# Optimization experiments

Hardware: AMD Instinct MI355X
Metric: run time of the kernel (lower is better)

Reference implementation:

```python
"""One streaming inference step of a hybrid chunk-causal encoder layer stack (DEPTH layers).

Each layer: RMSNorm -> ONE combined input projection whose columns are split into
  [diff-attention q (H x 2*D_QK) | k (H x 2*D_QK) | v (H x D_V) | short-conv gate B | short-conv gate C |
   short-conv input | branch gate a (D_MODEL) | branch gate b (D_MODEL)]
  branch A: differential attention (two softmax maps per head, learned lambda, per-head RMSNorm,
            T5 relative-position bias shared by all layers, block-causal chunk mask)
  branch B: short gated convolution  B * causal_dwconv3(C * x_in)
  each branch projected to D_MODEL, merged with per-channel sigmoid gates, one output projection,
  residual add; RMSNorm -> gated ConvFFN (causal depthwise width-3 conv between up-projection and
  activation) -> residual add. Final RMSNorm.

Inputs:
  x_prompt        (BATCH, SEQ, D_MODEL)          first SEQ frames of BATCH new streams (positions 0..SEQ-1)
  x_sample        (DEC_BATCH, DEC_SEQ, D_MODEL)  next frames of DEC_BATCH running streams (positions PAST_LEN..)
  cache_k         (DEPTH, DEC_BATCH, PAST_LEN, N_HEADS_A, 2*D_QK)  keys [k1|k2] of past frames
  cache_v         (DEPTH, DEC_BATCH, PAST_LEN, N_HEADS_A, D_V)     values of past frames
  state_conv_mix  (DEPTH, DEC_BATCH, CONV_W-1, WIDTH_B)            last conv-input rows (C * x_in)
  state_conv_ffn  (DEPTH, DEC_BATCH, FFN_CONV_W-1, 2*D_FF)         last up-projected rows
  weights (leading DEPTH axis except rel_bias and final_g).
Output tuple:
  (y_prompt (BATCH, SEQ, D_MODEL), y_sample (DEC_BATCH, DEC_SEQ, D_MODEL),
   k_prompt (DEPTH, BATCH, SEQ, N_HEADS_A, 2*D_QK), v_prompt (DEPTH, BATCH, SEQ, N_HEADS_A, D_V),
   conv_mix_prompt (DEPTH, BATCH, CONV_W-1, WIDTH_B), conv_ffn_prompt (DEPTH, BATCH, FFN_CONV_W-1, 2*D_FF),
   k_sample (DEPTH, DEC_BATCH, DEC_SEQ, N_HEADS_A, 2*D_QK), v_sample (DEPTH, DEC_BATCH, DEC_SEQ, N_HEADS_A, D_V),
   conv_mix_sample (DEPTH, DEC_BATCH, CONV_W-1, WIDTH_B), conv_ffn_sample (DEPTH, DEC_BATCH, FFN_CONV_W-1, 2*D_FF))
"""
import math
import jax, jax.numpy as jnp
from jax import lax

D_MODEL = 2048
BATCH = 4
SEQ = 4096
DEPTH = 1
DEC_BATCH = 16
DEC_SEQ = 64
PAST_LEN = 1024

CHUNK = 64
N_HEADS_A = 8
D_QK = 64
D_V = 2 * D_QK
WIDTH_A = N_HEADS_A * D_V
WIDTH_B = D_MODEL // 2
CONV_W = 3
D_FF = 5632
FFN_CONV_W = 3
N_BUCKETS = 32
MAX_DIST = 128
Q_BLOCK = 128
EPS = 1e-6
NEG_INF = -1e30
SPLIT_SIZES = (N_HEADS_A * 2 * D_QK, N_HEADS_A * 2 * D_QK, WIDTH_A, WIDTH_B, WIDTH_B, WIDTH_B, D_MODEL, D_MODEL)
IN_WIDTH = sum(SPLIT_SIZES)


def rms_norm(x, g):
    xf = x.astype(jnp.float32)
    y = xf * lax.rsqrt(jnp.mean(xf * xf, axis=-1, keepdims=True) + EPS)
    return (y * g.astype(jnp.float32)).astype(x.dtype)


def lambda_init_for(layer_idx):
    return 0.8 - 0.6 * math.exp(-0.3 * layer_idx)


def rel_bucket(rel):
    nb = N_BUCKETS // 2
    max_exact = nb // 2
    ret = jnp.where(rel > 0, nb, 0)
    n = jnp.abs(rel)
    large = max_exact + (jnp.log(jnp.maximum(n, 1).astype(jnp.float32) / max_exact)
                         / math.log(MAX_DIST / max_exact) * (nb - max_exact)).astype(jnp.int32)
    large = jnp.minimum(large, nb - 1)
    return ret + jnp.where(n < max_exact, n, large)


def position_bias(rel_bias, q_pos, k_pos):
    b = rel_bucket(k_pos[None, :] - q_pos[:, None])
    return jnp.transpose(rel_bias[b], (2, 0, 1)).astype(jnp.float32)


def diff_attn_core(q, k, v, q_pos, k_pos, rel_bias, lam):
    scale = D_QK ** -0.5
    q1, q2 = jnp.split(q, 2, axis=-1)
    k1, k2 = jnp.split(k, 2, axis=-1)
    bias = position_bias(rel_bias, q_pos, k_pos)
    mask = (k_pos[None, :] // CHUNK) <= (q_pos[:, None] // CHUNK)

    def probs(qa, ka):
        s = jnp.einsum('bqhd,bkhd->bhqk', qa, ka, preferred_element_type=jnp.float32) * scale + bias
        s = jnp.where(mask, s, NEG_INF)
        return jax.nn.softmax(s, axis=-1)

    a = probs(q1, k1) - lam * probs(q2, k2)
    return jnp.einsum('bhqk,bkhd->bqhd', a.astype(v.dtype), v)


def diff_attn_prompt(q, k, v, rel_bias, lam):
    B, S, H, _ = q.shape
    nblk = S // Q_BLOCK
    k_pos = jnp.arange(S)
    qb = q.reshape(B, nblk, Q_BLOCK, H, q.shape[-1]).swapaxes(0, 1)
    starts = jnp.arange(nblk) * Q_BLOCK

    def one(args):
        qi, s0 = args
        return diff_attn_core(qi, k, v, s0 + jnp.arange(Q_BLOCK), k_pos, rel_bias, lam)

    o = lax.map(one, (qb, starts))
    return o.swapaxes(0, 1).reshape(B, S, H, v.shape[-1])


def causal_dwconv(x, prev, w):
    T = x.shape[1]
    W = w.shape[0]
    xp = jnp.concatenate([prev.astype(x.dtype), x], axis=1)
    y = xp[:, 0:T] * w[0]
    for j in range(1, W):
        y = y + xp[:, j:j + T] * w[j]
    return y, xp[:, T:]


def split_cols(proj):
    out, off = [], 0
    for s in SPLIT_SIZES:
        out.append(proj[..., off:off + s])
        off += s
    return out


def trunk_layer(x, k_past, v_past, conv_prev, ffn_prev, rel_bias, lambda_init,
                norm1_g, w_in, lambda_q1, lambda_k1, lambda_q2, lambda_k2, subln_g,
                conv_w, w_proj_a, w_proj_b, w_o, norm2_g, w_up, ffn_conv_w, w_down):
    B, T, _ = x.shape
    xn = rms_norm(x, norm1_g)
    q, k, v, b_gate, c_gate, x_in, g_a, g_b = split_cols(xn @ w_in)
    q = q.reshape(B, T, N_HEADS_A, 2 * D_QK)
    k = k.reshape(B, T, N_HEADS_A, 2 * D_QK)
    v = v.reshape(B, T, N_HEADS_A, D_V)
    lam = (jnp.exp(jnp.sum(lambda_q1.astype(jnp.float32) * lambda_k1.astype(jnp.float32)))
           - jnp.exp(jnp.sum(lambda_q2.astype(jnp.float32) * lambda_k2.astype(jnp.float32)))
           + lambda_init)
    if k_past is None:
        o = diff_attn_prompt(q, k, v, rel_bias, lam)
    else:
        P = k_past.shape[1]
        keys = jnp.concatenate([k_past.astype(k.dtype), k], axis=1)
        vals = jnp.concatenate([v_past.astype(v.dtype), v], axis=1)
        o = diff_attn_core(q, keys, vals, P + jnp.arange(T), jnp.arange(P + T), rel_bias, lam)
    o = rms_norm(o, subln_g) * (1.0 - lambda_init)
    o = o.reshape(B, T, WIDTH_A)
    u = c_gate * x_in
    if conv_prev is None:
        conv_prev = jnp.zeros((B, CONV_W - 1, WIDTH_B), u.dtype)
    z, conv_state = causal_dwconv(u, conv_prev, conv_w)
    ob = b_gate * z
    merged = jax.nn.sigmoid(g_a) * (o @ w_proj_a) + jax.nn.sigmoid(g_b) * (ob @ w_proj_b)
    h = x + merged @ w_o
    hn = rms_norm(h, norm2_g)
    up = hn @ w_up
    if ffn_prev is None:
        ffn_prev = jnp.zeros((B, FFN_CONV_W - 1, 2 * D_FF), up.dtype)
    upc, ffn_state = causal_dwconv(up, ffn_prev, ffn_conv_w)
    gate, val = jnp.split(upc, 2, axis=-1)
    h = h + (jax.nn.silu(gate) * val) @ w_down
    return h, k, v, conv_state, ffn_state


def setup_inputs(seed: int = 0) -> dict:
    key = jax.random.key(seed)
    ks = jax.random.split(key, 24)
    f32 = jnp.float32
    nrm = lambda k, shp, s: jax.random.normal(k, shp, f32) * s
    return {
        "x_prompt": nrm(ks[0], (BATCH, SEQ, D_MODEL), 1.0),
        "x_sample": nrm(ks[1], (DEC_BATCH, DEC_SEQ, D_MODEL), 1.0),
        "cache_k": nrm(ks[2], (DEPTH, DEC_BATCH, PAST_LEN, N_HEADS_A, 2 * D_QK), 1.0),
        "cache_v": nrm(ks[3], (DEPTH, DEC_BATCH, PAST_LEN, N_HEADS_A, D_V), 1.0),
        "state_conv_mix": nrm(ks[4], (DEPTH, DEC_BATCH, CONV_W - 1, WIDTH_B), 1.0),
        "state_conv_ffn": nrm(ks[5], (DEPTH, DEC_BATCH, FFN_CONV_W - 1, 2 * D_FF), 1.0),
        "rel_bias": nrm(ks[6], (N_BUCKETS, N_HEADS_A), 0.5),
        "norm1_g": 1.0 + nrm(ks[7], (DEPTH, D_MODEL), 0.02),
        "w_in": nrm(ks[8], (DEPTH, D_MODEL, IN_WIDTH), D_MODEL ** -0.5),
        "lambda_q1": nrm(ks[9], (DEPTH, D_QK), 0.1),
        "lambda_k1": nrm(ks[10], (DEPTH, D_QK), 0.1),
        "lambda_q2": nrm(ks[11], (DEPTH, D_QK), 0.1),
        "lambda_k2": nrm(ks[12], (DEPTH, D_QK), 0.1),
        "subln_g": 1.0 + nrm(ks[13], (DEPTH, D_V), 0.02),
        "conv_w": nrm(ks[14], (DEPTH, CONV_W, WIDTH_B), CONV_W ** -0.5),
        "w_proj_a": nrm(ks[15], (DEPTH, WIDTH_A, D_MODEL), WIDTH_A ** -0.5),
        "w_proj_b": nrm(ks[16], (DEPTH, WIDTH_B, D_MODEL), WIDTH_B ** -0.5),
        "w_o": nrm(ks[17], (DEPTH, D_MODEL, D_MODEL), D_MODEL ** -0.5),
        "norm2_g": 1.0 + nrm(ks[18], (DEPTH, D_MODEL), 0.02),
        "w_up": nrm(ks[19], (DEPTH, D_MODEL, 2 * D_FF), D_MODEL ** -0.5),
        "ffn_conv_w": nrm(ks[20], (DEPTH, FFN_CONV_W, 2 * D_FF), FFN_CONV_W ** -0.5),
        "w_down": nrm(ks[21], (DEPTH, D_FF, D_MODEL), D_FF ** -0.5),
        "final_g": 1.0 + nrm(ks[22], (D_MODEL,), 0.02),
    }


def reference(x_prompt, x_sample, cache_k, cache_v, state_conv_mix, state_conv_ffn, rel_bias,
              norm1_g, w_in, lambda_q1, lambda_k1, lambda_q2, lambda_k2, subln_g, conv_w,
              w_proj_a, w_proj_b, w_o, norm2_g, w_up, ffn_conv_w, w_down, final_g):
    hp, hs = x_prompt, x_sample
    kp_l, vp_l, cmp_l, cfp_l = [], [], [], []
    ks_l, vs_l, cms_l, cfs_l = [], [], [], []
    for d in range(DEPTH):
        lp = (norm1_g[d], w_in[d], lambda_q1[d], lambda_k1[d], lambda_q2[d], lambda_k2[d], subln_g[d],
              conv_w[d], w_proj_a[d], w_proj_b[d], w_o[d], norm2_g[d], w_up[d], ffn_conv_w[d], w_down[d])
        li = lambda_init_for(d)
        hp, kp, vp, cmp_, cfp = trunk_layer(hp, None, None, None, None, rel_bias, li, *lp)
        hs, ks_, vs_, cms, cfs = trunk_layer(hs, cache_k[d], cache_v[d], state_conv_mix[d],
                                             state_conv_ffn[d], rel_bias, li, *lp)
        kp_l.append(kp); vp_l.append(vp); cmp_l.append(cmp_); cfp_l.append(cfp)
        ks_l.append(ks_); vs_l.append(vs_); cms_l.append(cms); cfs_l.append(cfs)
    y_prompt = rms_norm(hp, final_g)
    y_sample = rms_norm(hs, final_g)
    return (y_prompt, y_sample,
            jnp.stack(kp_l), jnp.stack(vp_l), jnp.stack(cmp_l), jnp.stack(cfp_l),
            jnp.stack(ks_l), jnp.stack(vs_l), jnp.stack(cms_l), jnp.stack(cfs_l))
```

## Files before the change

### kernel.hip

```cpp
#include <hip/hip_runtime.h>
#include <hip/hip_cooperative_groups.h>
#include <cstdio>
#include <cstdint>
namespace cg = cooperative_groups;

#ifndef PROBE_DUP
#define PROBE_DUP 0
#endif
#ifndef MK_MULTI
#define MK_MULTI 0
#endif

#define LAS __attribute__((address_space(3)))
typedef unsigned short bf16_t;
typedef short bf16x8 __attribute__((ext_vector_type(8)));
typedef float f32x4 __attribute__((ext_vector_type(4)));
typedef float f32x16 __attribute__((ext_vector_type(16)));
typedef unsigned u32x4 __attribute__((ext_vector_type(4)));
typedef unsigned u32x2 __attribute__((ext_vector_type(2)));
typedef float f32x2_t __attribute__((ext_vector_type(2)));
typedef __bf16 bf16x2_t __attribute__((ext_vector_type(2)));

constexpr int DM = 2048, NBATCH = 4, SEQ = 4096, DBATCH = 16, DSEQ = 64, PAST = 1024;
constexpr int MP = NBATCH * SEQ, MS = DBATCH * DSEQ, MTOT = MP + MS;
// ... 178 lines not shown
    f32x4 acc[2][2][4][2];
#pragma unroll
    for (int m = 0; m < 4; ++m)
#pragma unroll
        for (int n = 0; n < 2; ++n) acc[0][0][m][n] = (f32x4){0.f, 0.f, 0.f, 0.f};
#define QSTAGE(r, kt) do { _Pragma("unroll") for (int _i = 0; _i < 2; ++_i) { \
        __builtin_amdgcn_global_load_lds((const unsigned*)(cA + (size_t)(kt) * (BK * 2) + voffA[_i]), (LAS unsigned*)(lds + (r) * HTB + ldsw + _i * 8192), 16, 0, 0); \
        __builtin_amdgcn_global_load_lds((const unsigned*)(cB + (size_t)(kt) * (BK * 2) + voffB[_i]), (LAS unsigned*)(lds + (4 + (r)) * HTB + ldsw + _i * 8192), 16, 0, 0); } } while (0)
    for (int part = 0; part < Epi::NPART; ++part) {
        QSTAGE(0, 0); QSTAGE(1, 1); QSTAGE(2, 2);
        for (int t = 0; t < nt; ++t) {
            if (t + 3 < nt) { QSTAGE((t + 3) & 3, t + 3); asm volatile("s_waitcnt vmcnt(12)" ::: "memory"); }
            else if (t + 2 < nt) asm volatile("s_waitcnt vmcnt(8)" ::: "memory");
            else if (t + 1 < nt) asm volatile("s_waitcnt vmcnt(4)" ::: "memory");
            else asm volatile("s_waitcnt vmcnt(0)" ::: "memory");
            __builtin_amdgcn_s_barrier();
            const int r = t & 3;
            bf16x8 At[4][2], B0[2][2];
#pragma unroll
            for (int m = 0; m < 4; ++m)
#pragma unroll
                for (int k = 0; k < 2; ++k) At[m][k] = *(const LAS bf16x8*)(lds + r * HTB + aoff + m * 2048 + k * 1024);
#pragma unroll
            for (int n = 0; n < 2; ++n)
#pragma unroll
                for (int k = 0; k < 2; ++k) B0[n][k] = *(const LAS bf16x8*)(lds + (4 + r) * HTB + boff + n * 2048 + k * 1024);
            asm volatile("s_waitcnt lgkmcnt(0)" ::: "memory");
#pragma unroll
            for (int m = 0; m < 4; ++m)
#pragma unroll
                for (int n = 0; n < 2; ++n)
#pragma unroll
                    for (int k = 0; k < 2; ++k) acc[0][0][m][n] = __builtin_amdgcn_mfma_f32_16x16x32_bf16(B0[n][k], At[m][k], acc[0][0][m][n], 0, 0, 0);
            __builtin_amdgcn_s_barrier();
        }
        if constexpr (Epi::NPART > 1) { if (part + 1 < Epi::NPART) { E.template mid<1, 1>(acc, u, wr, wc, fr, fq); cA += (size_t)K * 2; cB += (size_t)K * 2; } }
    }
#undef QSTAGE
    E.template operator()<1, 1>(acc, u, wr, wc, fr, fq);
}
}
using pg8::Unit;

#define EPI_ARGS f32x4 (&acc)[2][2][4][2], const Unit& u, int wr, int wc, int fr, int fq
__device__ __forceinline__ void store_bf8(bf16_t* p, f32x4 v0, f32x4 v1) {
    u32x4 w; w.x = cvtpk(v0[0], v0[1]); w.y = cvtpk(v0[2], v0[3]); w.z = cvtpk(v1[0], v1[1]); w.w = cvtpk(v1[2], v1[3]); *(u32x4*)p = w;
}

struct Epi1 {
    static constexpr int NPART = 1;
    bf16_t* proj; float* out; bf16_t* vtp; bf16_t* vtn; const float* rstd1;
    __device__ __forceinline__ void operator()(EPI_ARGS) const {
        const int pn = u.pn; const bool samp = u.pm >= 64;
        const int colt = pn * 256 + wc * 32 + 8 * fq;
#pragma unroll
        for (int ai = 0; ai < 2; ++ai)
#pragma unroll
            for (int m = 0; m < 4; ++m) {
                const int row = u.pm * 256 + ai * 128 + wr * 64 + m * 16 + fr;
                { const float rs = rstd1[row];
#pragma unroll
                  for (int bj = 0; bj < 2; ++bj) { acc[ai][bj][m][0] *= rs; acc[ai][bj][m][1] *= rs; } }
                if (pn >= 24) {
                    const int ch0 = (pn - 24) * 128 + wc * 32 + 8 * fq; f32x4 r0, r1, s0, s1;
#pragma unroll
                    for (int e = 0; e < 4; ++e) {
                        const float ea0 = __builtin_amdgcn_exp2f(-acc[ai][0][m][0][e] * LOG2E), eb0 = __builtin_amdgcn_exp2f(-acc[ai][1][m][0][e] * LOG2E);
                        const float ea1 = __builtin_amdgcn_exp2f(-acc[ai][0][m][1][e] * LOG2E), eb1 = __builtin_amdgcn_exp2f(-acc[ai][1][m][1][e] * LOG2E);
                        r0[e] = (1.f + eb0) * __builtin_amdgcn_rcpf(1.f + ea0); r1[e] = (1.f + eb1) * __builtin_amdgcn_rcpf(1.f + ea1);
                        s0[e] = __builtin_amdgcn_rcpf(1.f + eb0); s1[e] = __builtin_amdgcn_rcpf(1.f + eb1);
                    }
                    store_bf8(proj + (size_t)row * PLD + PC_GA + ch0, r0, r1); store_bf8(proj + (size_t)row * PLD + PC_GB + ch0, s0, s1);
                    continue;
                }
                if (pn >= 16) {
                    const int ch0 = (pn - 16) * 128 + wc * 32 + 8 * fq;
                    store_bf8(proj + (size_t)row * PLD + PC_C + ch0, acc[ai][0][m][0] * acc[ai][1][m][0], acc[ai][0][m][1] * acc[ai][1][m][1]);
                    continue;
                }
#pragma unroll
                for (int bj = 0; bj < 2; ++bj) {
                    const int col = colt + bj * 128; const f32x4 v0 = acc[ai][bj][m][0], v1 = acc[ai][bj][m][1];
                    if (pn < 8 || pn >= 12) { const int pcol = col < 2048 ? col : col - 1024; store_bf8(proj + (size_t)row * PLD + pcol, v0, v1); }
                    if (pn >= 4 && pn < 8) {
                        float* o = samp ? out + O_KS + (size_t)(row - MP) * 1024 + (col - 1024) : out + O_KP + (size_t)row * 1024 + (col - 1024);
                        *(f32x4*)o = v0; *(f32x4*)(o + 4) = v1;
                    }
                    if (pn >= 8 && pn < 12) {
                        const int cv = col - 2048;
                        float* o = samp ? out + O_VS + (size_t)(row - MP) * 1024 + cv : out + O_VP + (size_t)row * 1024 + cv;
                        *(f32x4*)o = v0; *(f32x4*)(o + 4) = v1;
                        bf16_t* vt; size_t pitch;
                        if (samp) { const int r2 = row - MP; vt = vtn + ((size_t)(r2 >> 6) * 1024 + cv) * 64 + (r2 & 63); pitch = 64; }
                        else { vt = vtp + ((size_t)(row >> 12) * 1024 + cv) * 4096 + (row & 4095); pitch = 4096; }
#pragma unroll
                        for (int e = 0; e < 4; ++e) { vt[(size_t)e * pitch] = (bf16_t)(cvtpk(v0[e], 0.f) & 0xffffu); vt[(size_t)(e + 4) * pitch] = (bf16_t)(cvtpk(v1[e], 0.f) & 0xffffu); }
                    }
                }
            }
    }
};

struct Epi3 {
    static constexpr int NPART = 2;
    const bf16_t* proj; bf16_t* merged;
    template <int NAI = 2, int NBJ = 2>
    __device__ __forceinline__ void mid(EPI_ARGS) const {
        unsigned lo_ = (unsigned)((wr * 64 + fr) * PLD + wc * 32 + 8 * fq) * 2u; asm volatile("" : "+v"(lo_));
        const char* pb = (const char*)proj + (((size_t)u.pm * 256 + u.ra) * PLD + u.pn * 256 + u.cb) * 2;
#pragma unroll
        for (int ai = 0; ai < NAI; ++ai)
#pragma unroll
            for (int m = 0; m < 4; ++m) {
#pragma unroll
                for (int bj = 0; bj < NBJ; ++bj) {
                    const unsigned off = lo_ + (unsigned)(((ai * 128 + m * 16) * PLD + bj * 128) * 2);
                    const u32x4 rv = *(const u32x4*)(pb + off + PC_GA * 2);
                    acc[ai][bj][m][0][0] *= bflo(rv[0]); acc[ai][bj][m][0][1] *= bfhi(rv[0]); acc[ai][bj][m][0][2] *= bflo(rv[1]); acc[ai][bj][m][0][3] *= bfhi(rv[1]);
                    acc[ai][bj][m][1][0] *= bflo(rv[2]); acc[ai][bj][m][1][1] *= bfhi(rv[2]); acc[ai][bj][m][1][2] *= bflo(rv[3]); acc[ai][bj][m][1][3] *= bfhi(rv[3]);
                    asm volatile("" : "+v"(acc[ai][bj][m][0]), "+v"(acc[ai][bj][m][1]) :: "memory");
                }
            }
    }
    template <int NAI = 2, int NBJ = 2>
    __device__ __forceinline__ void operator()(EPI_ARGS) const {
        unsigned lo_ = (unsigned)((wr * 64 + fr) * PLD + wc * 32 + 8 * fq) * 2u; asm volatile("" : "+v"(lo_));
        unsigned mo_ = (unsigned)((wr * 64 + fr) * DM + wc * 32 + 8 * fq) * 2u; asm volatile("" : "+v"(mo_));
        const char* pb = (const char*)proj + (((size_t)u.pm * 256 + u.ra) * PLD + u.pn * 256 + u.cb) * 2;
        char* mb = (char*)merged + (((size_t)u.pm * 256 + u.ra) * DM + u.pn * 256 + u.cb) * 2;
#pragma unroll
        for (int ai = 0; ai < NAI; ++ai)
#pragma unroll
            for (int m = 0; m < 4; ++m) {
#pragma unroll
                for (int bj = 0; bj < NBJ; ++bj) {
                    const unsigned off = lo_ + (unsigned)(((ai * 128 + m * 16) * PLD + bj * 128) * 2);
                    const u32x4 gb = *(const u32x4*)(pb + off + PC_GB * 2);
                    f32x4 v0 = acc[ai][bj][m][0], v1 = acc[ai][bj][m][1];
                    v0[0] *= bflo(gb[0]); v0[1] *= bfhi(gb[0]); v0[2] *= bflo(gb[1]); v0[3] *= bfhi(gb[1]);
                    v1[0] *= bflo(gb[2]); v1[1] *= bfhi(gb[2]); v1[2] *= bflo(gb[3]); v1[3] *= bfhi(gb[3]);
                    store_bf8((bf16_t*)(mb + mo_ + (unsigned)(((ai * 128 + m * 16) * DM + bj * 128) * 2)), v0, v1);
                }
                asm volatile("" ::: "memory");
            }
    }
};

struct Epi4 {
    static constexpr int NPART = 1;
    const bf16_t* xb; bf16_t* hb; float* rowss;
    template <int NAI = 2, int NBJ = 2>
    __device__ __forceinline__ void operator()(EPI_ARGS) const {
        const int col0 = u.pn * 256 + u.cb + wc * 32 + 8 * fq;
#pragma unroll
        for (int ai = 0; ai < NAI; ++ai)
#pragma unroll
            for (int m = 0; m < 4; ++m) {
                const int row = u.pm * 256 + u.ra + ai * 128 + wr * 64 + m * 16 + fr;
                float ss = 0.f;
#pragma unroll
                for (int bj = 0; bj < NBJ; ++bj) {
                    const int col = col0 + bj * 128;
                    const u32x4 xv = *(const u32x4*)(xb + (size_t)row * DM + col);
                    f32x4 h0 = acc[ai][bj][m][0], h1 = acc[ai][bj][m][1];
                    h0[0] += bflo(xv[0]); h0[1] += bfhi(xv[0]); h0[2] += bflo(xv[1]); h0[3] += bfhi(xv[1]);
                    h1[0] += bflo(xv[2]); h1[1] += bfhi(xv[2]); h1[2] += bflo(xv[3]); h1[3] += bfhi(xv[3]);
                    store_bf8(hb + (size_t)row * DM + col, h0, h1);
                    ss += (h0[0] * h0[0] + h0[1] * h0[1]) + (h0[2] * h0[2] + h0[3] * h0[3]) + (h1[0] * h1[0] + h1[1] * h1[1]) + (h1[2] * h1[2] + h1[3] * h1[3]);
                }
                ss += __shfl_xor(ss, 16); ss += __shfl_xor(ss, 32);
                if (fq == 0) atomicAdd(rowss + row, ss);
            }
    }
};

struct Epi5 {
    static constexpr int NPART = 1;
    const float* rowss; const float* cw; const float* st_in; bf16_t* act; float* th; float* out; LAS unsigned char* xb;
    __device__ __forceinline__ void operator()(EPI_ARGS) const {
        const int pm = u.pm, pn = u.pn; const bool samp = pm >= 64;
        const int cl = wc * 32 + 8 * fq, ch0 = pn * 128 + cl;
        LAS float* cwl = (LAS float*)(xb + 8192);
        const int ct_ = threadIdx.x;
        const float cw0 = cw[(size_t)(ct_ >> 8) * (2 * DFF) + ((ct_ >> 7) & 1) * DFF + pn * 128 + (ct_ & 127)];
        const float cw1 = (ct_ < 256) ? cw[(size_t)2 * (2 * DFF) + ((ct_ >> 7) & 1) * DFF + pn * 128 + (ct_ & 127)] : 0.f;
#pragma unroll
        for (int ai = 0; ai < 2; ++ai) {
            const int blk = 2 * ai + wr, R0 = pm * 256 + ai * 128 + wr * 64;
#pragma unroll
            for (int m = 0; m < 4; ++m) {
                const float rs = __builtin_amdgcn_rsqf(rowss[R0 + 16 * m + fr] * (1.0f / DM) + EPS);
#pragma unroll
                for (int bj = 0; bj < 2; ++bj)
#pragma unroll
                    for (int n = 0; n < 2; ++n) acc[ai][bj][m][n] *= rs;
            }
            if (fr >= 14) {
                const int tr = fr - 14;
#pragma unroll
                for (int bj = 0; bj < 2; ++bj)
#pragma unroll
                    for (int n = 0; n < 2; ++n) {
                        const f32x4 v = acc[ai][bj][3][n]; const int gc = bj * DFF + ch0 + 4 * n;
                        *(LAS f32x4*)(xb + ((blk * 2 + tr) * 256 + bj * 128 + cl + 4 * n) * 4) = v;
                        if (samp) { const int b = (pm - 64) * 4 + blk; *(f32x4*)(out + O_CFS + (size_t)(b * 2 + tr) * (2 * DFF) + gc) = v; }
                        else if (blk == 3) {
                            *(f32x4*)(th + (size_t)(pm * 4 + 2 + tr) * (2 * DFF) + gc) = v;
                            if ((pm & 15) == 15) *(f32x4*)(out + O_CFP + (size_t)((pm >> 4) * 2 + tr) * (2 * DFF) + gc) = v;
                        }
                    }
            }
            if (!samp && blk == 0 && fr < 2) {
#pragma unroll
                for (int bj = 0; bj < 2; ++bj)
#pragma unroll
                    for (int n = 0; n < 2; ++n) *(f32x4*)(th + (size_t)(pm * 4 + fr) * (2 * DFF) + bj * DFF + ch0 + 4 * n) = acc[ai][bj][0][n];
            }
        }
        cwl[ct_] = cw0; if (ct_ < 256) cwl[512 + ct_] = cw1;
        asm volatile("s_waitcnt lgkmcnt(0)" ::: "memory"); __builtin_amdgcn_s_barrier(); asm volatile("" ::: "memory");
#pragma unroll
        for (int ai = 0; ai < 2; ++ai) {
            const int blk = 2 * ai + wr, R0 = pm * 256 + ai * 128 + wr * 64;
#pragma unroll
            for (int n = 0; n < 2; ++n) {
                f32x4 w[3][2], P[2];
#pragma unroll
                for (int j = 0; j < 3; ++j)
#pragma unroll
                    for (int bj = 0; bj < 2; ++bj) w[j][bj] = *(const LAS f32x4*)(cwl + (j * 2 + bj) * 128 + cl + 4 * n);
#pragma unroll
                for (int bj = 0; bj < 2; ++bj) P[bj] = (f32x4){0.f, 0.f, 0.f, 0.f};
                if (fr >= 14) {
                    const int tr = fr - 14;
                    if (samp) {
                        const int b = (pm - 64) * 4 + blk;
#pragma unroll
                        for (int bj = 0; bj < 2; ++bj) P[bj] = *(const f32x4*)(st_in + (size_t)(b * 2 + tr) * (2 * DFF) + bj * DFF + ch0 + 4 * n);
                    } else if (blk > 0) {
#pragma unroll
                        for (int bj = 0; bj < 2; ++bj) P[bj] = *(const LAS f32x4*)(xb + (((blk - 1) * 2 + tr) * 256 + bj * 128 + cl + 4 * n) * 4);
                    }
                }
#pragma unroll
                for (int m = 0; m < 4; ++m) {
                    const int row = R0 + 16 * m + fr;
                    f32x4 yv[2];
#pragma unroll
                    for (int bj = 0; bj < 2; ++bj)
#pragma unroll
                        for (int e = 0; e < 4; ++e) {
                            const float x = acc[ai][bj][m][n][e];
                            const float pr = (m == 0) ? P[bj][e] : acc[ai][bj][(m + 3) & 3][n][e];
                            const float x1 = dppf<0x111>(x) + dppf<0x10F>(pr);
                            const float x2 = dppf<0x112>(x) + dppf<0x10E>(pr);
                            float y_ = __builtin_fmaf(w[0][bj][e], x2, __builtin_fmaf(w[1][bj][e], x1, w[2][bj][e] * x)); asm("" : "+v"(y_));
                            yv[bj][e] = y_;
                        }
                    u32x2 o;
                    o.x = cvtpk(yv[0][0] * sigmoidf_(yv[0][0]) * yv[1][0], yv[0][1] * sigmoidf_(yv[0][1]) * yv[1][1]);
                    o.y = cvtpk(yv[0][2] * sigmoidf_(yv[0][2]) * yv[1][2], yv[0][3] * sigmoidf_(yv[0][3]) * yv[1][3]);
                    *(u32x2*)(act + (size_t)row * DFF + ch0 + 4 * n) = o;
                }
                asm volatile("" ::: "memory");
            }
        }
    }
};

struct Epi6 {
    static constexpr int NPART = 1;
    bf16_t* hb;
    template <int NAI = 2, int NBJ = 2>
    __device__ __forceinline__ void operator()(EPI_ARGS) const {
        const int col0 = u.pn * 256 + u.cb + wc * 32 + 8 * fq;
#pragma unroll
        for (int ai = 0; ai < NAI; ++ai)
#pragma unroll
            for (int m = 0; m < 4; ++m) {
                const int row = u.pm * 256 + u.ra + ai * 128 + wr * 64 + m * 16 + fr;
#pragma unroll
                for (int bj = 0; bj < NBJ; ++bj) {
                    bf16_t* p = hb + (size_t)row * DM + col0 + bj * 128;
                    const u32x4 hv = *(const u32x4*)p;
                    f32x4 h0 = acc[ai][bj][m][0], h1 = acc[ai][bj][m][1];
                    h0[0] += bflo(hv[0]); h0[1] += bfhi(hv[0]); h0[2] += bflo(hv[1]); h0[3] += bfhi(hv[1]);
                    h1[0] += bflo(hv[2]); h1[1] += bfhi(hv[2]); h1[2] += bflo(hv[3]); h1[3] += bfhi(hv[3]);
                    store_bf8(p, h0, h1);
                }
            }
    }
};

struct Epi6S {
    static constexpr int NPART = 1;
    float* scr;
    template <int NAI = 2, int NBJ = 2>
    __device__ __forceinline__ void operator()(EPI_ARGS) const {
        const int col0 = u.cb + wc * 32 + 8 * fq;
#pragma unroll
        for (int ai = 0; ai < NAI; ++ai)
#pragma unroll
            for (int m = 0; m < 4; ++m) {
                const int row = u.ra + ai * 128 + wr * 64 + m * 16 + fr;
#pragma unroll
                for (int bj = 0; bj < NBJ; ++bj) { float* p = scr + row * 256 + col0 + bj * 128; *(f32x4*)p = acc[ai][bj][m][0]; *(f32x4*)(p + 4) = acc[ai][bj][m][1]; }
            }
    }
};

__device__ __forceinline__ float wave_sum(float v) {
#pragma unroll
    for (int o = 1; o < 64; o <<= 1) v += __shfl_xor(v, o);
    return v;
}
template <int MODE>
__device__ __forceinline__ void transpose_item(const float* W, int N, bf16_t* WT, int ldt, int coff, LAS float* scr, int item, int lane, const float* g) {
    const int nblk = N / 32, kb = item / nblk, nb = item % nblk, k0 = 64 * kb, n0 = 32 * nb;
#pragma unroll 8
    for (int i = 0; i < 32; ++i) { const int kk = 2 * i + (lane >> 5); float v = W[(size_t)(k0 + kk) * N + n0 + (lane & 31)]; if (MODE >= 1) v *= g[k0 + kk]; scr[kk * 33 + (lane & 31)] = v; }
    asm volatile("s_waitcnt lgkmcnt(0)" ::: "memory");
    const int c = lane & 7;
#pragma unroll
    for (int j = 0; j < 4; ++j) {
        const int n = (lane >> 3) + 8 * j; const LAS float* s = scr + (8 * c) * 33 + n;
        u32x4 o; o.x = cvtpk(s[0 * 33], s[1 * 33]); o.y = cvtpk(s[2 * 33], s[3 * 33]); o.z = cvtpk(s[4 * 33], s[5 * 33]); o.w = cvtpk(s[6 * 33], s[7 * 33]);
        int dr = n0 + n;
        if (MODE == 1) { dr = (dr < DFF) ? 256 * (dr >> 7) + (dr & 127) : 256 * ((dr - DFF) >> 7) + 128 + ((dr - DFF) & 127); }
        if (MODE == 2) {
            if (dr >= 6144) { const int t = dr - 6144, ch = t & 2047; dr = 6144 + 256 * (ch >> 7) + ((t >> 11) << 7) + (ch & 127); }
            else if (dr >= 4096) { const int t = dr - 4096, ch = t & 1023; dr = 4096 + 256 * (ch >> 7) + ((t >> 10) << 7) + (ch & 127); }
        }
        *(u32x4*)(WT + (size_t)dr * ldt + coff + k0 + 8 * c) = o;
    }
    asm volatile("s_waitcnt lgkmcnt(0)" ::: "memory");
}

__device__ __forceinline__ int rel_bucket(int rel) {
    const int n = rel < 0 ? -rel : rel; int b;
    if (n < 8) b = n; else b = n < 12 ? 8 : n < 16 ? 9 : n < 23 ? 10 : n < 32 ? 11 : n < 46 ? 12 : n < 64 ? 13 : n < 91 ? 14 : 15;
    return (rel > 0 ? 16 : 0) + b;
}

namespace att {
constexpr int KSL = 64 * 144, KBUF = 2 * KSL, VBUF = 128 * 144, STAGE = KBUF + VBUF;
constexpr int PER_XCD = 16 + 128;
__device__ __forceinline__ int crow(int r, int hi) { return (r & 3) + 8 * (r >> 2) + 4 * hi; }

struct Ctx { const bf16_t* proj; const bf16_t* kc; const bf16_t* vtc; const bf16_t* vtp; const bf16_t* vtn; bf16_t* oob; const float* subln; float lam; };

__device__ __forceinline__ void unit(const Ctx& C, int xq, int idx, LAS unsigned char* lds) {
    bool samp; int b, h, cp;
    if (idx < 16) { samp = true; const int s_ = xq * 16 + idx; b = s_ >> 3; h = s_ & 7; cp = 8; }
    else { samp = false; const int v = idx - 16, id = xq * 4 + (v >> 5); b = id >> 3; h = id & 7; cp = 31 - (v & 31); }
    const int nt = samp ? 17 : 2 * cp + 2;
    const int tid = threadIdx.x, lane = tid & 63, wid = __builtin_amdgcn_readfirstlane(tid >> 6);
    const int q = lane & 31, hi = lane >> 5, mp = wid >> 2, rb = wid & 3;
    const int cw = samp ? 16 : 2 * cp + (rb >> 1);
    const bool valid = !samp || rb < 2;
    const int qrow = samp ? MP + b * 64 + 32 * (rb & 1) + q : b * SEQ + 128 * cp + 32 * rb + q;
    bf16x8 qf[4];
    { const bf16_t* qp = C.proj + (size_t)qrow * PLD + PC_Q + h * 128 + mp * 64 + hi * 8;
#pragma unroll
      for (int d0 = 0; d0 < 4; ++d0) qf[d0] = *(const bf16x8*)(qp + d0 * 16); }
    u32x4 krA[2], vrA[2], krB[2], vrB[2];
#define ATT_LOAD(j, kr, vr) do { const bf16_t* kp_; const bf16_t* vp_; size_t kpi_, vpi_; \
        if (!samp) { kp_ = C.proj + ((size_t)b * SEQ + 64 * (j)) * PLD + PC_K + h * 128; kpi_ = PLD; vp_ = C.vtp + ((size_t)(b * 8 + h) * 128) * SEQ + 64 * (j); vpi_ = SEQ; } \
        else if ((j) < 16) { kp_ = C.kc + ((size_t)b * PAST + 64 * (j)) * 1024 + h * 128; kpi_ = 1024; vp_ = C.vtc + ((size_t)(b * 8 + h) * 128) * PAST + 64 * (j); vpi_ = PAST; } \
        else { kp_ = C.proj + ((size_t)MP + b * 64) * PLD + PC_K + h * 128; kpi_ = PLD; vp_ = C.vtn + ((size_t)(b * 8 + h) * 128) * 64; vpi_ = 64; } \
        _Pragma("unroll") for (int i_ = 0; i_ < 2; ++i_) { const int id_ = tid + 512 * i_; \
            kr[i_] = *(const u32x4*)(kp_ + (size_t)(id_ >> 4) * kpi_ + (id_ & 15) * 8); vr[i_] = *(const u32x4*)(vp_ + (size_t)(id_ >> 3) * vpi_ + (id_ & 7) * 8); } } while (0)
#define ATT_STORE(buf, kr, vr) do { LAS unsigned char* sb_ = lds + (buf) * STAGE; \
        _Pragma("unroll") for (int i_ = 0; i_ < 2; ++i_) { const int id_ = tid + 512 * i_; \
            *(LAS u32x4*)(sb_ + ((id_ & 15) >> 3) * KSL + (id_ >> 4) * 144 + (id_ & 7) * 16) = kr[i_]; *(LAS u32x4*)(sb_ + KBUF + (id_ >> 3) * 144 + (id_ & 7) * 16) = vr[i_]; } } while (0)
    ATT_LOAD(0, krA, vrA); ATT_STORE(0, krA, vrA);
    if (nt > 1) ATT_LOAD(1, krA, vrA);
    if (nt > 2) ATT_LOAD(2, krB, vrB);
    __syncthreads();
    const int pi = 16 * (q >> 4) + 8 * ((q >> 2) & 1) + 4 * ((q >> 3) & 1) + (q & 3);
    const int koff = mp * KSL + pi * 144 + hi * 16;
    const int voff = KBUF + q * 144 + hi * 16;
    const LAS float* tab = (const LAS float*)(lds + TAB_OFF) + h * 256;
    const float b15 = tab[0];
    constexpr float C2 = 0.125f * LOG2E;
    f32x16 O[4];
#pragma unroll
    for (int i = 0; i < 4; ++i)
#pragma unroll
        for (int r = 0; r < 16; ++r) O[i][r] = 0.f;
    float mrun = -1e30f, lrun = 0.f;
    auto tile = [&](const LAS unsigned char* sb, int j) __attribute__((always_inline)) {

        f32x16 S0, S1;
#pragma unroll
        for (int r = 0; r < 16; ++r) { S0[r] = 0.f; S1[r] = 0.f; }
#pragma unroll
        for (int d0 = 0; d0 < 4; ++d0) {
            const bf16x8 a0 = *(const LAS bf16x8*)(sb + koff + d0 * 32), a1 = *(const LAS bf16x8*)(sb + koff + 32 * 144 + d0 * 32);
            S0 = __builtin_amdgcn_mfma_f32_32x32x16_bf16(a0, qf[d0], S0, 0, 0, 0);
            S1 = __builtin_amdgcn_mfma_f32_32x32x16_bf16(a1, qf[d0], S1, 0, 0, 0);
        }
        if (j + 3 <= cw) {
#pragma unroll
            for (int r = 0; r < 16; ++r) { float a_ = __builtin_fmaf(S0[r], C2, b15), b_ = __builtin_fmaf(S1[r], C2, b15); asm("" : "+v"(a_)); asm("" : "+v"(b_)); S0[r] = a_; S1[r] = b_; }
        } else {
            const LAS float* tb = tab + (64 * (j - cw) + 8 * hi - 32 * (rb & 1) - q + 191);
#pragma unroll
            for (int r = 0; r < 16; ++r) { S0[r] = S0[r] * C2 + tb[16 * (r >> 3) + (r & 7)]; S1[r] = S1[r] * C2 + tb[32 + 16 * (r >> 3) + (r & 7)]; }
        }
        float rm = __builtin_fmaxf(__builtin_fmaxf(S0[0], S1[0]), S0[1]);
        rm = __builtin_fmaxf(__builtin_fmaxf(rm, S1[1]), S0[2]); rm = __builtin_fmaxf(__builtin_fmaxf(rm, S1[2]), S0[3]);
#pragma unroll
        for (int r = 3; r < 15; r += 2) { rm = __builtin_fmaxf(__builtin_fmaxf(rm, S1[r]), S0[r + 1]); rm = __builtin_fmaxf(__builtin_fmaxf(rm, S1[r + 1]), S0[r + 2]); }
        rm = __builtin_fmaxf(rm, S1[15]);
        { float ra = rm, rbv = rm; swap32(ra, rbv); rm = __builtin_fmaxf(ra, rbv); }
        if (__any(rm > mrun + 8.f)) {
            const float mn = __builtin_fmaxf(mrun, rm), al = __builtin_amdgcn_exp2f(mrun - mn);
            mrun = mn; lrun *= al;
#pragma unroll
            for (int i = 0; i < 4; ++i)
#pragma unroll
                for (int r = 0; r < 16; ++r) O[i][r] *= al;
        }
        float ls0 = 0.f, ls1 = 0.f;
#pragma unroll
        for (int r = 0; r < 16; ++r) {
            float a_ = __builtin_amdgcn_exp2f(S0[r] - mrun), b_ = __builtin_amdgcn_exp2f(S1[r] - mrun);
            S0[r] = a_; S1[r] = b_; ls0 += a_; asm("" : "+v"(ls0)); ls1 += b_; asm("" : "+v"(ls1));
        }
        lrun += ls0 + ls1;
        bf16x8 pb[4];
#pragma unroll
        for (int mm = 0; mm < 2; ++mm) {
            u32x4 w0, w1;
            w0.x = cvtpk(S0[8 * mm + 0], S0[8 * mm + 1]); w0.y = cvtpk(S0[8 * mm + 2], S0[8 * mm + 3]); w0.z = cvtpk(S0[8 * mm + 4], S0[8 * mm + 5]); w0.w = cvtpk(S0[8 * mm + 6], S0[8 * mm + 7]);
            w1.x = cvtpk(S1[8 * mm + 0], S1[8 * mm + 1]); w1.y = cvtpk(S1[8 * mm + 2], S1[8 * mm + 3]); w1.z = cvtpk(S1[8 * mm + 4], S1[8 * mm + 5]); w1.w = cvtpk(S1[8 * mm + 6], S1[8 * mm + 7]);
            pb[mm] = __builtin_bit_cast(bf16x8, w0); pb[2 + mm] = __builtin_bit_cast(bf16x8, w1);
        }
#pragma unroll
        for (int kk = 0; kk < 4; ++kk)
#pragma unroll
            for (int i = 0; i < 4; ++i) {
                const bf16x8 av = *(const LAS bf16x8*)(sb + voff + i * 32 * 144 + kk * 32);
                O[i] = __builtin_amdgcn_mfma_f32_32x32x16_bf16(av, pb[kk], O[i], 0, 0, 0);
            }
    };
    for (int j = 0; j < nt; j += 2) {
        if (valid && j <= cw) tile(lds, j);
        if (j + 1 < nt) ATT_STORE(1, krA, vrA);
        if (j + 3 < nt) ATT_LOAD(j + 3, krA, vrA);
        __syncthreads();
        if (j + 1 >= nt) break;
        if (valid && j + 1 <= cw) tile(lds + STAGE, j + 1);
        if (j + 2 < nt) ATT_STORE(0, krB, vrB);
        if (j + 4 < nt) ATT_LOAD(j + 4, krB, vrB);
        __syncthreads();
    }
#undef ATT_LOAD
#undef ATT_STORE
    { float ra = lrun, rbv = lrun; swap32(ra, rbv); lrun = ra + rbv; }
    const float inv = 1.0f / lrun;
    LAS float* X = (LAS float*)lds + rb * 4096;
    if (mp == 1 && valid) {
#pragma unroll
        for (int i = 0; i < 4; ++i)
#pragma unroll
            for (int r = 0; r < 16; ++r) X[(32 * i + crow(r, hi)) * 32 + q] = O[i][r] * inv;
    }
    __syncthreads();
    if (mp == 0 && valid) {
        float ss = 0.f;
#pragma unroll
        for (int i = 0; i < 4; ++i)
#pragma unroll
            for (int r = 0; r < 16; ++r) { const float o = O[i][r] * inv - C.lam * X[(32 * i + crow(r, hi)) * 32 + q]; O[i][r] = o; ss += o * o; }
        { float ra = ss, rbv = ss; swap32(ra, rbv); ss = ra + rbv; }
        const float rn = __builtin_amdgcn_rsqf(ss * (1.0f / DV) + EPS) * 0.8f;
        bf16_t* op = C.oob + (size_t)qrow * DM + h * 128;
#pragma unroll
        for (int i = 0; i < 4; ++i)
#pragma unroll
            for (int g4 = 0; g4 < 4; ++g4) {
                const int dv0 = 32 * i + 8 * g4 + 4 * hi; const f32x4 sg = *(const f32x4*)(C.subln + dv0);
                u32x2 w; w.x = cvtpk(O[i][4 * g4 + 0] * rn * sg[0], O[i][4 * g4 + 1] * rn * sg[1]); w.y = cvtpk(O[i][4 * g4 + 2] * rn * sg[2], O[i][4 * g4 + 3] * rn * sg[3]);
                *(u32x2*)(op + dv0) = w;
            }
    }
    __syncthreads();
}
}

#define RLX_AGENT __ATOMIC_RELAXED, __HIP_MEMORY_SCOPE_AGENT
#define XB_TMO      128
#define XB_XCNT(j)  (256  + 64 * (j))
#define XB_XSUB(j)  (1280 + 64 * (j))
#define XB_XGEN(j)  (2304 + 64 * (j))
#define XB_TOP      3328
#define XB_TOPGEN   3392
#define XCD_BAR_WORDS 3456
#define XB_SPIN_CAP (1u << 18)

__device__ __forceinline__ unsigned xb_ld(unsigned* p)              { return __hip_atomic_load(p, __ATOMIC_RELAXED, __HIP_MEMORY_SCOPE_AGENT); }
__device__ __forceinline__ unsigned xb_add(unsigned* p, unsigned v) { return __hip_atomic_fetch_add(p, v, __ATOMIC_RELAXED, __HIP_MEMORY_SCOPE_AGENT); }
__device__ __forceinline__ unsigned xb_xcc_id() { return (unsigned)__builtin_amdgcn_s_getreg((3 << 11) | 20) & 0xFu; }
#define XB_SPIN(cond, bar) do { unsigned _sp = 0; while (cond) { __builtin_amdgcn_s_sleep(1); \
    if ((++_sp & 255u) == 0u) { if (xb_ld(&(bar)[XB_TMO])) break; if (_sp > XB_SPIN_CAP) { atomicAdd(&(bar)[XB_TMO], 1u); break; } } } } while (0)

struct XcdBarrier {
    unsigned* bar; unsigned x;
    volatile LAS unsigned* st;
};

__device__ __forceinline__ XcdBarrier xcd_barrier_post(unsigned* bar, volatile LAS unsigned* st) {
    XcdBarrier b; b.bar = bar; b.x = xb_xcc_id(); b.st = st;
    if (threadIdx.x == 0) (void)xb_add(&bar[XB_XCNT(b.x)], 1u);
    return b;
}
__device__ __forceinline__ void xcd_barrier_complete(unsigned* bar, unsigned x, unsigned& nloc, unsigned& nx) {
    const unsigned G = gridDim.x * gridDim.y * gridDim.z;
    unsigned sum, cnt, mine, sp = 0u;
    for (;;) {
        sum = 0u; cnt = 0u; mine = 0u;
#pragma unroll
        for (unsigned j = 0; j < 16; ++j) { const unsigned c = xb_ld(&bar[XB_XCNT(j)]); sum += c; cnt += (c > 0u) ? 1u : 0u; mine = (j == x) ? c : mine; }
        if (sum == G) break;
        __builtin_amdgcn_s_sleep(1);
        if ((++sp & 255u) == 0u) { if (xb_ld(&bar[XB_TMO])) break; if (sp > XB_SPIN_CAP) { atomicAdd(&bar[XB_TMO], 1u); break; } }
    }
    nloc = mine > 0u ? mine : 1u; nx = cnt > 0u ? cnt : 1u;
}

__device__ __forceinline__ void xcd_barrier(const XcdBarrier& b) {
    asm volatile("s_waitcnt vmcnt(0)" ::: "memory");
    __syncthreads();
    if (threadIdx.x == 0) {
        unsigned* bar = b.bar;
// ... 15 lines not shown
        } else {
            XB_SPIN(xb_ld(&bar[XB_XGEN(b.x)]) == gen, bar);
            __builtin_amdgcn_fence(__ATOMIC_ACQUIRE, "agent");
            asm volatile("s_waitcnt vmcnt(0)" ::: "memory");
        }
    }
    __syncthreads();
}


struct Args { const float* in[23]; float* out; unsigned char* ws; int ph_lo, ph_hi; };
enum { I_XP = 0, I_XS, I_CK, I_CV, I_SCM, I_SCF, I_RB, I_N1, I_WIN, I_LQ1, I_LK1, I_LQ2, I_LK2, I_SUB, I_CW, I_WA, I_WB, I_WO, I_N2, I_WUP, I_FCW, I_WDN, I_FG };
constexpr int NPH = 9;

__global__ void __launch_bounds__(512, 2) mk_fwd(Args a) {
    extern __shared__ __attribute__((aligned(16))) unsigned char lds_raw[];
    LAS unsigned char* lds = (LAS unsigned char*)lds_raw;
    const int tid = threadIdx.x, lane = tid & 63, wave = __builtin_amdgcn_readfirstlane(tid >> 6);
    const int G = gridDim.x, bx = blockIdx.x;
    const int gw = bx * 8 + wave, NGW = G * 8;
    unsigned char* ws = a.ws; float* out = a.out;
    unsigned* ctl = (unsigned*)(ws + WS_CTL); float* rowss = (float*)(ws + WS_ROWSS);
    bf16_t* WIN = (bf16_t*)(ws + WS_WIN); bf16_t* WAB = (bf16_t*)(ws + WS_WAB); bf16_t* WO = (bf16_t*)(ws + WS_WO);
    bf16_t* PROJ = (bf16_t*)(ws + WS_PROJ); bf16_t* KC = (bf16_t*)(ws + WS_KC); bf16_t* VTC = (bf16_t*)(ws + WS_VTC);
    bf16_t* VTP = (bf16_t*)(ws + WS_VTP); bf16_t* VTN = (bf16_t*)(ws + WS_VTN); bf16_t* MERGED = (bf16_t*)(ws + WS_MERGED);
    bf16_t* WUP = (bf16_t*)(ws + WS_WUP); bf16_t* WDN = (bf16_t*)(ws + WS_WDN); bf16_t* HB = (bf16_t*)(ws + WS_HB);
    bf16_t* ACT = (bf16_t*)(ws + WS_ACT); float* TH = (float*)(ws + WS_TH);
    bf16_t* XB = (bf16_t*)(out + O_Y) + (size_t)MTOT * DM;
    bf16_t* OOB = (bf16_t*)(out + O_Y); float* rstd1 = (float*)(ws + WS_RSTD1);
    const int lo = a.ph_lo, hi_ = a.ph_hi;
#ifndef PH_MASK
#define PH_MASK 0x1ff
#endif
#define IN(k) (((PH_MASK >> (k)) & 1) && lo <= (k) && (k) < hi_)
    const int QLIM = (G == 256) ? 512 : 0x7fffffff;
#define QUARTERS(EPI) if (G == 256 && bx < 128) { Unit qu; S.unit_of(512 + (bx >> 2), qu); qu.ra = ((bx >> 1) & 1) * 128; qu.cb = (bx & 1) * 128; pg8::gemm_quarter<EPI>(lds, g, qu, E); }
    volatile LAS unsigned* bst = (volatile LAS unsigned*)(lds + MISC_OFF + 32);
    if (tid < 2) bst[tid] = 0u;
    __syncthreads();
    XcdBarrier xbar = xcd_barrier_post(ctl + 4096, bst);
    if (a.ph_hi > NPH) cg::this_grid().sync();
#define SEAM(k) do { if (IN(k) && IN((k) + 1)) xcd_barrier(xbar); } while (0)
    LAS float* scr = (LAS float*)(lds + wave * 16384);

    for (int rep_ = 0; rep_ < (PROBE_DUP == 100 ? 2 : 1); ++rep_)
    if (IN(0)) {
        constexpr int I_IN = 32 * 320, I_A = 16 * 64, I_O = 32 * 64, I_V = 16 * 32;
        constexpr int NIT = I_IN + 2 * I_A + I_O + 16 * I_V;
        for (int it = gw; it < NIT; it += NGW) {
            int r = it;
            if (r < I_IN) { transpose_item<2>(a.in[I_WIN], NIN, WIN, DM, 0, scr, r, lane, a.in[I_N1]); continue; } r -= I_IN;
            if (r < I_A) { transpose_item<0>(a.in[I_WA], DM, WAB, 2048, 0, scr, r, lane, nullptr); continue; } r -= I_A;
            if (r < I_A) { transpose_item<0>(a.in[I_WB], DM, WAB, 2048, 1024, scr, r, lane, nullptr); continue; } r -= I_A;
            if (r < I_O) { transpose_item<0>(a.in[I_WO], DM, WO, DM, 0, scr, r, lane, nullptr); continue; } r -= I_O;
            { const int bb = r / I_V; transpose_item<0>(a.in[I_CV] + (size_t)bb * PAST * 1024, 1024, VTC + (size_t)bb * 1024 * PAST, PAST, 0, scr, r % I_V, lane, nullptr); }
        }
        for (int m = gw; m < MTOT; m += NGW) {
            const float* xr = (m < MP) ? a.in[I_XP] + (size_t)m * DM : a.in[I_XS] + (size_t)(m - MP) * DM;
            f32x4 v[8]; float s = 0.f;
#pragma unroll
            for (int j = 0; j < 8; ++j) { v[j] = *(const f32x4*)(xr + 4 * lane + 256 * j); s += (v[j][0] * v[j][0] + v[j][1] * v[j][1]) + (v[j][2] * v[j][2] + v[j][3] * v[j][3]); }
            const float rstd = __builtin_amdgcn_rsqf(wave_sum(s) * (1.0f / DM) + EPS);
            if (lane == 0) rstd1[m] = rstd;
#pragma unroll
            for (int j = 0; j < 8; ++j) { u32x2 w; w.x = cvtpk(v[j][0], v[j][1]); w.y = cvtpk(v[j][2], v[j][3]);
                *(u32x2*)(XB + (size_t)m * DM + 4 * lane + 256 * j) = w; }
        }
        for (size_t i = (size_t)gw; i < (size_t)DBATCH * PAST * 1024 / 512; i += NGW) {
            const float* s = a.in[I_CK] + i * 512 + lane * 8; const f32x4 v0 = *(const f32x4*)s, v1 = *(const f32x4*)(s + 4);
            store_bf8(KC + i * 512 + lane * 8, v0, v1);
        }
    }
    SEAM(0);
    if (IN(1)) {
        pg8::Gemm g{XB, WIN, DM, DM, DM}; pg8::StaticOrder S; S.init(MTOT / 256, NIN / 256, G, bx);
        Epi1 E{PROJ, out, VTP, VTN, rstd1};
        pg8::gemm_phase<Epi1>(lds, g, S, E);
    }
    SEAM(1);
    if (IN(2)) {
        for (int i = tid; i < 8 * 256; i += 512) { const int hh = i >> 8, rel = (i & 255) - 191; ((LAS float*)(lds + TAB_OFF))[i] = a.in[I_RB][rel_bucket(rel) * NH + hh] * LOG2E; }
        float d1 = 0.f, d2 = 0.f;
        for (int i = 0; i < 64; ++i) { d1 += a.in[I_LQ1][i] * a.in[I_LK1][i]; d2 += a.in[I_LQ2][i] * a.in[I_LK2][i]; }
        att::Ctx C{PROJ, KC, VTC, VTP, VTN, OOB, a.in[I_SUB], __expf(d1) - __expf(d2) + 0.2f};
        LAS int* misc = (LAS int*)(lds + MISC_OFF);
        __syncthreads();
        for (int rep_ = 0; rep_ < (PROBE_DUP == 2 ? 2 : 1); ++rep_)
        for (int qi = 0; qi < 8; ++qi) {
            const int xq = (bx + qi) & 7;
            for (;;) {
                if (tid == 0) misc[0] = (int)atomicAdd(ctl + 64 * (xq + 8 * rep_), 1u);
                __syncthreads();
                const int idx = misc[0];
                __syncthreads();
                if (idx >= att::PER_XCD) break;
                att::unit(C, xq, idx, lds);
            }
        }
        const float* cwm = a.in[I_CW];
        for (int it = bx * 512 + tid; it < (MTOT / 8) * 128; it += G * 512) {
            const int cg8 = it & 127, r0 = (it >> 7) * 8, ch = cg8 * 8;
            const bool samp = r0 >= MP; const int t0 = samp ? ((r0 - MP) & 63) : (r0 & (SEQ - 1));
            float w0[8], w1[8], w2[8], u1[8], u2[8];
#pragma unroll
            for (int e = 0; e < 8; ++e) { w0[e] = cwm[ch + e]; w1[e] = cwm[1024 + ch + e]; w2[e] = cwm[2048 + ch + e]; }
            if (t0 == 0) {
                if (samp) { const float* st = a.in[I_SCM] + (size_t)((r0 - MP) >> 6) * 2048 + ch;
#pragma unroll
                    for (int e = 0; e < 8; ++e) { u2[e] = st[e]; u1[e] = st[1024 + e]; } }
                else {
#pragma unroll
                    for (int e = 0; e < 8; ++e) { u2[e] = 0.f; u1[e] = 0.f; } }
            } else {
                const bf16_t* p2 = PROJ + (size_t)(r0 - 2) * PLD + ch; const bf16_t* p1 = p2 + PLD;
                const u32x4 c2 = *(const u32x4*)(p2 + PC_C), c1 = *(const u32x4*)(p1 + PC_C);
#pragma unroll
                for (int w = 0; w < 4; ++w) { u2[2 * w] = bflo(c2[w]); u2[2 * w + 1] = bfhi(c2[w]); u1[2 * w] = bflo(c1[w]); u1[2 * w + 1] = bfhi(c1[w]); }
            }
#pragma unroll
            for (int rr = 0; rr < 8; ++rr) {
                const int row = r0 + rr; const bf16_t* p = PROJ + (size_t)row * PLD + ch;
                const u32x4 cc = *(const u32x4*)(p + PC_C), bb = *(const u32x4*)(p + PC_B);
                float uu[8], ob[8];
#pragma unroll
                for (int w = 0; w < 4; ++w) { uu[2 * w] = bflo(cc[w]); uu[2 * w + 1] = bfhi(cc[w]); }
#pragma unroll
                for (int w = 0; w < 4; ++w) {
                    ob[2 * w] = bflo(bb[w]) * (w0[2 * w] * u2[2 * w] + w1[2 * w] * u1[2 * w] + w2[2 * w] * uu[2 * w]);
                    ob[2 * w + 1] = bfhi(bb[w]) * (w0[2 * w + 1] * u2[2 * w + 1] + w1[2 * w + 1] * u1[2 * w + 1] + w2[2 * w + 1] * uu[2 * w + 1]);
                }
                u32x4 o; o.x = cvtpk(ob[0], ob[1]); o.y = cvtpk(ob[2], ob[3]); o.z = cvtpk(ob[4], ob[5]); o.w = cvtpk(ob[6], ob[7]);
                *(u32x4*)(OOB + (size_t)row * DM + 1024 + ch) = o;
                const int t = t0 + rr;
                if (samp ? (t >= DSEQ - 2) : (t >= SEQ - 2)) {
                    float* so = samp ? out + O_CMS + (size_t)(((row - MP) >> 6) * 2 + (t - (DSEQ - 2))) * 1024 + ch : out + O_CMP + (size_t)((row >> 12) * 2 + (t - (SEQ - 2))) * 1024 + ch;
                    *(f32x4*)so = (f32x4){uu[0], uu[1], uu[2], uu[3]}; *(f32x4*)(so + 4) = (f32x4){uu[4], uu[5], uu[6], uu[7]};
                }
#pragma unroll
                for (int e = 0; e < 8; ++e) { u2[e] = u1[e]; u1[e] = uu[e]; }
            }
        }
    }
    SEAM(2);
    if (IN(3)) {
        constexpr int I_U = 32 * 352, I_D = 88 * 64;
        for (int it = gw; it < I_U + I_D; it += NGW) {
            if (it < I_U) transpose_item<1>(a.in[I_WUP], 2 * DFF, WUP, DM, 0, scr, it, lane, a.in[I_N2]);
            else transpose_item<0>(a.in[I_WDN], DM, WDN, DFF, 0, scr, it - I_U, lane, nullptr);
        }
        __syncthreads();
        pg8::Gemm g{OOB, WAB, DM, DM, 1024}; pg8::StaticOrder S; S.init(MTOT / 256, DM / 256, G, bx, QLIM);
        Epi3 E{PROJ, MERGED};
        QUARTERS(Epi3)
        pg8::gemm_phase<Epi3>(lds, g, S, E);
    }
    SEAM(3);
    if (IN(4)) {
        pg8::Gemm g{MERGED, WO, DM, DM, DM}; pg8::StaticOrder S; S.init(MTOT / 256, DM / 256, G, bx, QLIM);
        Epi4 E{XB, HB, rowss};
        QUARTERS(Epi4)
        pg8::gemm_phase<Epi4>(lds, g, S, E);
    }
    SEAM(4);
    if (IN(5)) {
        pg8::Gemm g{HB, WUP, DM, DM, DM}; pg8::StaticOrder S; S.init(MTOT / 256, (2 * DFF) / 256, G, bx);
        Epi5 E{rowss, a.in[I_FCW], a.in[I_SCF], ACT, TH, out, lds + XB_OFF};
        pg8::gemm_phase<Epi5>(lds, g, S, E);
// ... 92 lines not shown
```

Measured before the change: 2.549 ms.

## Move fp32 K/V output writes from projection epilogue into attention tile loop

The fp32 k/v output stores are removed from the input-projection GEMM epilogue and done instead in the attention phase. There each unit converts the bf16 K/V tiles already staged in LDS back to fp32 and writes them out for its own chunk range. Separately, the FFN conv epilogue stops staging conv weights through LDS and reads them straight from global memory. The aim is to shorten the GEMM epilogue and hide the output writes behind attention compute. The risk is that the outputs now carry bf16-rounded values instead of fp32, and coverage depends on the jo chunk selection writing every row exactly once.

```diff
diff --git a/kernel.hip b/kernel.hip
--- a/kernel.hip
+++ b/kernel.hip
@@ -284,14 +284,8 @@
                 for (int bj = 0; bj < 2; ++bj) {
                     const int col = colt + bj * 128; const f32x4 v0 = acc[ai][bj][m][0], v1 = acc[ai][bj][m][1];
                     if (pn < 8 || pn >= 12) { const int pcol = col < 2048 ? col : col - 1024; store_bf8(proj + (size_t)row * PLD + pcol, v0, v1); }
-                    if (pn >= 4 && pn < 8) {
-                        float* o = samp ? out + O_KS + (size_t)(row - MP) * 1024 + (col - 1024) : out + O_KP + (size_t)row * 1024 + (col - 1024);
-                        *(f32x4*)o = v0; *(f32x4*)(o + 4) = v1;
-                    }
                     if (pn >= 8 && pn < 12) {
                         const int cv = col - 2048;
-                        float* o = samp ? out + O_VS + (size_t)(row - MP) * 1024 + cv : out + O_VP + (size_t)row * 1024 + cv;
-                        *(f32x4*)o = v0; *(f32x4*)(o + 4) = v1;
                         bf16_t* vt; size_t pitch;
                         if (samp) { const int r2 = row - MP; vt = vtn + ((size_t)(r2 >> 6) * 1024 + cv) * 64 + (r2 & 63); pitch = 64; }
                         else { vt = vtp + ((size_t)(row >> 12) * 1024 + cv) * 4096 + (row & 4095); pitch = 4096; }
@@ -382,10 +376,6 @@
     __device__ __forceinline__ void operator()(EPI_ARGS) const {
         const int pm = u.pm, pn = u.pn; const bool samp = pm >= 64;
         const int cl = wc * 32 + 8 * fq, ch0 = pn * 128 + cl;
-        LAS float* cwl = (LAS float*)(xb + 8192);
-        const int ct_ = threadIdx.x;
-        const float cw0 = cw[(size_t)(ct_ >> 8) * (2 * DFF) + ((ct_ >> 7) & 1) * DFF + pn * 128 + (ct_ & 127)];
-        const float cw1 = (ct_ < 256) ? cw[(size_t)2 * (2 * DFF) + ((ct_ >> 7) & 1) * DFF + pn * 128 + (ct_ & 127)] : 0.f;
 #pragma unroll
         for (int ai = 0; ai < 2; ++ai) {
             const int blk = 2 * ai + wr, R0 = pm * 256 + ai * 128 + wr * 64;
@@ -419,7 +409,6 @@
                     for (int n = 0; n < 2; ++n) *(f32x4*)(th + (size_t)(pm * 4 + fr) * (2 * DFF) + bj * DFF + ch0 + 4 * n) = acc[ai][bj][0][n];
             }
         }
-        cwl[ct_] = cw0; if (ct_ < 256) cwl[512 + ct_] = cw1;
         asm volatile("s_waitcnt lgkmcnt(0)" ::: "memory"); __builtin_amdgcn_s_barrier(); asm volatile("" ::: "memory");
 #pragma unroll
         for (int ai = 0; ai < 2; ++ai) {
@@ -430,7 +419,7 @@
 #pragma unroll
                 for (int j = 0; j < 3; ++j)
 #pragma unroll
-                    for (int bj = 0; bj < 2; ++bj) w[j][bj] = *(const LAS f32x4*)(cwl + (j * 2 + bj) * 128 + cl + 4 * n);
+                    for (int bj = 0; bj < 2; ++bj) w[j][bj] = *(const f32x4*)(cw + (size_t)j * (2 * DFF) + bj * DFF + ch0 + 4 * n);
 #pragma unroll
                 for (int bj = 0; bj < 2; ++bj) P[bj] = (f32x4){0.f, 0.f, 0.f, 0.f};
                 if (fr >= 14) {
@@ -549,7 +538,7 @@
 constexpr int PER_XCD = 16 + 128;
 __device__ __forceinline__ int crow(int r, int hi) { return (r & 3) + 8 * (r >> 2) + 4 * hi; }
 
-struct Ctx { const bf16_t* proj; const bf16_t* kc; const bf16_t* vtc; const bf16_t* vtp; const bf16_t* vtn; bf16_t* oob; const float* subln; float lam; };
+struct Ctx { const bf16_t* proj; const bf16_t* kc; const bf16_t* vtc; const bf16_t* vtp; const bf16_t* vtn; bf16_t* oob; const float* subln; float lam; float* out; };
 
 __device__ __forceinline__ void unit(const Ctx& C, int xq, int idx, LAS unsigned char* lds) {
     bool samp; int b, h, cp;
@@ -647,13 +636,27 @@
                 O[i] = __builtin_amdgcn_mfma_f32_32x32x16_bf16(av, pb[kk], O[i], 0, 0, 0);
             }
     };
+    auto kv_out = [&](const LAS unsigned char* sb, int j) __attribute__((always_inline)) {
+        const size_t row0 = samp ? (size_t)b * 64 : (size_t)b * SEQ + 64 * j;
+        float* ko = C.out + (samp ? O_KS : O_KP) + row0 * 1024 + h * 128; float* vo = C.out + (samp ? O_VS : O_VP) + row0 * 1024 + h * 128;
+        { const int key = tid >> 3, part = tid & 7; const LAS unsigned char* p = sb + (part >> 2) * KSL + key * 144 + (part & 3) * 32;
+          const u32x4 w0 = *(const LAS u32x4*)p, w1 = *(const LAS u32x4*)(p + 16); float* o = ko + (size_t)key * 1024 + part * 16;
+          *(f32x4*)o = (f32x4){bflo(w0[0]), bfhi(w0[0]), bflo(w0[1]), bfhi(w0[1])}; *(f32x4*)(o + 4) = (f32x4){bflo(w0[2]), bfhi(w0[2]), bflo(w0[3]), bfhi(w0[3])};
+          *(f32x4*)(o + 8) = (f32x4){bflo(w1[0]), bfhi(w1[0]), bflo(w1[1]), bfhi(w1[1])}; *(f32x4*)(o + 12) = (f32x4){bflo(w1[2]), bfhi(w1[2]), bflo(w1[3]), bfhi(w1[3])}; }
+        { const int key = tid & 63, dv0 = (tid >> 6) * 16; const LAS unsigned short* p = (const LAS unsigned short*)(sb + KBUF + dv0 * 144 + key * 2); float* o = vo + (size_t)key * 1024 + dv0;
+#pragma unroll
+          for (int g4 = 0; g4 < 4; ++g4) *(f32x4*)(o + 4 * g4) = (f32x4){bf2f(p[(4 * g4 + 0) * 72]), bf2f(p[(4 * g4 + 1) * 72]), bf2f(p[(4 * g4 + 2) * 72]), bf2f(p[(4 * g4 + 3) * 72])}; }
+    };
+    const int jo = samp ? 16 : nt - 2;
     for (int j = 0; j < nt; j += 2) {
         if (valid && j <= cw) tile(lds, j);
+        if (j >= jo) kv_out(lds, j);
         if (j + 1 < nt) ATT_STORE(1, krA, vrA);
         if (j + 3 < nt) ATT_LOAD(j + 3, krA, vrA);
         __syncthreads();
         if (j + 1 >= nt) break;
         if (valid && j + 1 <= cw) tile(lds + STAGE, j + 1);
+        if (j + 1 >= jo) kv_out(lds + STAGE, j + 1);
         if (j + 2 < nt) ATT_STORE(0, krB, vrB);
         if (j + 4 < nt) ATT_LOAD(j + 4, krB, vrB);
         __syncthreads();
@@ -835,7 +838,7 @@
         for (int i = tid; i < 8 * 256; i += 512) { const int hh = i >> 8, rel = (i & 255) - 191; ((LAS float*)(lds + TAB_OFF))[i] = a.in[I_RB][rel_bucket(rel) * NH + hh] * LOG2E; }
         float d1 = 0.f, d2 = 0.f;
         for (int i = 0; i < 64; ++i) { d1 += a.in[I_LQ1][i] * a.in[I_LK1][i]; d2 += a.in[I_LQ2][i] * a.in[I_LK2][i]; }
-        att::Ctx C{PROJ, KC, VTC, VTP, VTN, OOB, a.in[I_SUB], __expf(d1) - __expf(d2) + 0.2f};
+        att::Ctx C{PROJ, KC, VTC, VTP, VTN, OOB, a.in[I_SUB], __expf(d1) - __expf(d2) + 0.2f, out};
         LAS int* misc = (LAS int*)(lds + MISC_OFF);
         __syncthreads();
         for (int rep_ = 0; rep_ < (PROBE_DUP == 2 ? 2 : 1); ++rep_)
```

Measured after the change: 2.538 ms (median of 2 runs). No clear change (-0.4%).
